# Optimization experiments

Measured on AMD Instinct MI355X. Metric: run time of the kernel, lower is better.

The kernel has to match this reference:

```python
"""Hybrid parallel-head-group decoder trunk (Hymba-style integration), DEPTH layers.

Each layer: adaLN(c) -> pre-RMSNorm -> ONE combined input projection whose columns are
partitioned into three head groups (multi-head latent attention, Conformer convolution
module, chunked causal spatial-gating MLP), each with its own SiLU gate path ->
concatenation over head groups -> ONE output projection -> post-RMSNorm -> adaLN-gated
residual add.

Inputs:  x (BATCH, SEQ, D_MODEL) f32, c (BATCH, D_MODEL) f32, positions (BATCH, SEQ) int32,
         per-layer parameters stacked along a leading DEPTH axis.
Output:  (BATCH, SEQ, D_MODEL)
"""
import jax, jax.numpy as jnp
from jax import lax
import numpy as np

D_MODEL = 1024
BATCH = 4
SEQ = 8192
DEPTH = 2

D_MIX = D_MODEL
NORM_EPS = 1e-6
ATT_HEADS = 4
QK_NOPE_DIM = 128
QK_ROPE_DIM = 64
V_HEAD_DIM = 128
ATT_WIDTH = ATT_HEADS * V_HEAD_DIM
Q_LORA_RANK = D_MODEL // 4
KV_LORA_RANK = D_MODEL // 8
ROPE_THETA = 10000.0
Q_BLOCK = 128
CONV_WIDTH = D_MIX // 4
CONV_KERNEL = 31
SGU_WIDTH = D_MIX // 4
SGU_GROUPS = 4
SGU_GROUP_DIM = SGU_WIDTH // SGU_GROUPS
SGU_CHUNK = 128
IN_SPLITS = (Q_LORA_RANK, KV_LORA_RANK, QK_ROPE_DIM, ATT_WIDTH,
             CONV_WIDTH, CONV_WIDTH, CONV_WIDTH,
             SGU_WIDTH, SGU_WIDTH, SGU_WIDTH)
D_IN = Q_LORA_RANK + KV_LORA_RANK + QK_ROPE_DIM + ATT_WIDTH + 3 * CONV_WIDTH + 3 * SGU_WIDTH


def rms_norm(x, g):
    xf = x.astype(jnp.float32)
    y = xf * lax.rsqrt(jnp.mean(xf * xf, axis=-1, keepdims=True) + NORM_EPS)
    return (y * g.astype(jnp.float32)).astype(x.dtype)


def layer_norm(x, g, b):
    xf = x.astype(jnp.float32)
    mu = jnp.mean(xf, axis=-1, keepdims=True)
    var = jnp.mean(jnp.square(xf - mu), axis=-1, keepdims=True)
    y = (xf - mu) * lax.rsqrt(var + NORM_EPS)
    return (y * g.astype(jnp.float32) + b.astype(jnp.float32)).astype(x.dtype)


def apply_rope(x, cos, sin):
    half = x.shape[-1] // 2
    x1, x2 = x[..., :half], x[..., half:]
    return jnp.concatenate([x1 * cos - x2 * sin, x2 * cos + x1 * sin], axis=-1)


def mla_mixer(q_lat, kv_lat, k_rope, positions, q_norm_g, w_uq, kv_norm_g, w_ukv):
    """Causal multi-head latent attention; returns (B, S, ATT_WIDTH)."""
    B, S, _ = q_lat.shape
    q = (rms_norm(q_lat, q_norm_g) @ w_uq).reshape(B, S, ATT_HEADS, QK_NOPE_DIM + QK_ROPE_DIM)
    q_nope, q_rope = q[..., :QK_NOPE_DIM], q[..., QK_NOPE_DIM:]
    kv = (rms_norm(kv_lat, kv_norm_g) @ w_ukv).reshape(B, S, ATT_HEADS, QK_NOPE_DIM + V_HEAD_DIM)
    k_nope, v = kv[..., :QK_NOPE_DIM], kv[..., QK_NOPE_DIM:]
    inv_freq = ROPE_THETA ** (-jnp.arange(0, QK_ROPE_DIM, 2, dtype=jnp.float32) / QK_ROPE_DIM)
    ang = positions.astype(jnp.float32)[..., None] * inv_freq
    cos, sin = jnp.cos(ang).astype(q.dtype), jnp.sin(ang).astype(q.dtype)
    q_rope = apply_rope(q_rope, cos[:, :, None, :], sin[:, :, None, :])
    k_rope = apply_rope(k_rope, cos, sin)
    scale = (QK_NOPE_DIM + QK_ROPE_DIM) ** -0.5
    nb = S // Q_BLOCK
    qn_blocks = q_nope.reshape(B, nb, Q_BLOCK, ATT_HEADS, QK_NOPE_DIM).transpose(1, 0, 2, 3, 4)
    qr_blocks = q_rope.reshape(B, nb, Q_BLOCK, ATT_HEADS, QK_ROPE_DIM).transpose(1, 0, 2, 3, 4)
    k_pos = jnp.arange(S)

    def one_block(args):
        qn, qr, blk = args
        s = (jnp.einsum('bqhd,bkhd->bhqk', qn, k_nope)
             + jnp.einsum('bqhr,bkr->bhqk', qr, k_rope)).astype(jnp.float32) * scale
        q_pos = blk * Q_BLOCK + jnp.arange(Q_BLOCK)
        s = jnp.where(k_pos[None, :] <= q_pos[:, None], s, -jnp.inf)
        p = jax.nn.softmax(s, axis=-1).astype(v.dtype)
        return jnp.einsum('bhqk,bkhd->bqhd', p, v)

    out = lax.map(one_block, (qn_blocks, qr_blocks, jnp.arange(nb)))
    return out.transpose(1, 0, 2, 3, 4).reshape(B, S, ATT_WIDTH)


def conv_mixer(a, b, conv_w, conv_b, ln_g, ln_b, w_pw2):
    """Conformer conv module: GLU -> causal depthwise conv(31) -> LayerNorm -> swish -> pointwise."""
    h = a * jax.nn.sigmoid(b)
    h = lax.conv_general_dilated(
        h, conv_w[:, None, :].astype(h.dtype), window_strides=(1,),
        padding=[(CONV_KERNEL - 1, 0)],
        dimension_numbers=('NWC', 'WIO', 'NWC'),
        feature_group_count=CONV_WIDTH) + conv_b
    h = jax.nn.silu(layer_norm(h, ln_g, ln_b))
    return h @ w_pw2


def sgu_mixer(u, v, ln_g, ln_b, w_s, b_s):
    """gMLP spatial gating in causal chunks of SGU_CHUNK positions: u * (W_s v + b)."""
    u = jax.nn.gelu(u, approximate=False)
    v = layer_norm(jax.nn.gelu(v, approximate=False), ln_g, ln_b)
    B, S, _ = v.shape
    nc = S // SGU_CHUNK
    v = v.reshape(B, nc, SGU_CHUNK, SGU_GROUPS, SGU_GROUP_DIM)
    causal = jnp.tril(jnp.ones((SGU_CHUNK, SGU_CHUNK), dtype=bool))
    w = jnp.where(causal[None], w_s, jnp.zeros_like(w_s))
    sv = jnp.einsum('gts,bnsgc->bntgc', w, v) + b_s.T[None, None, :, :, None]
    return u * sv.reshape(B, S, SGU_WIDTH)


def hybrid_layer(x, c, positions, w_ada, b_ada, g_pre, g_post, w_in, q_norm_g, w_uq,
                 kv_norm_g, w_ukv, conv_w, conv_b, conv_ln_g, conv_ln_b, w_pw2,
                 sgu_ln_g, sgu_ln_b, w_s, b_s, w_out):
    mod = jax.nn.silu(c) @ w_ada + b_ada
    shift, scale, gate = jnp.split(mod, 3, axis=-1)
    h = rms_norm(x, g_pre) * (1 + scale[:, None, :]) + shift[:, None, :]
    z = h @ w_in
    (q_lat, kv_lat, k_rope, g_att, conv_a, conv_b_in, g_conv,
     sgu_u, sgu_v, g_sgu) = jnp.split(z, np.cumsum(IN_SPLITS)[:-1].tolist(), axis=-1)
    y_att = mla_mixer(q_lat, kv_lat, k_rope, positions, q_norm_g, w_uq, kv_norm_g, w_ukv)
    y_conv = conv_mixer(conv_a, conv_b_in, conv_w, conv_b, conv_ln_g, conv_ln_b, w_pw2)
    y_sgu = sgu_mixer(sgu_u, sgu_v, sgu_ln_g, sgu_ln_b, w_s, b_s)
    y = jnp.concatenate([y_att * jax.nn.silu(g_att),
                         y_conv * jax.nn.silu(g_conv),
                         y_sgu * jax.nn.silu(g_sgu)], axis=-1) @ w_out
    return x + gate[:, None, :] * rms_norm(y, g_post)


def setup_inputs(seed: int = 0) -> dict:
    key = jax.random.key(seed)
    ks = jax.random.split(key, 32)
    f32 = jnp.float32
    L = DEPTH

    def nrm(k, shape, s):
        return jax.random.normal(k, shape, f32) * s

    def gain(k, shape):
        return 1.0 + 0.02 * jax.random.normal(k, shape, f32)

    b_ada = jnp.concatenate([nrm(ks[3], (L, D_MODEL), 0.02),
                             nrm(ks[4], (L, D_MODEL), 0.02),
                             gain(ks[5], (L, D_MODEL))], axis=-1)
    return {
        "x": jax.random.normal(ks[0], (BATCH, SEQ, D_MODEL), f32),
        "c": jax.random.normal(ks[1], (BATCH, D_MODEL), f32),
        "positions": jnp.tile(jnp.arange(SEQ, dtype=jnp.int32)[None, :], (BATCH, 1)),
        "w_ada": nrm(ks[2], (L, D_MODEL, 3 * D_MODEL), 0.1 * D_MODEL ** -0.5),
        "b_ada": b_ada,
        "g_pre": gain(ks[6], (L, D_MODEL)),
        "g_post": gain(ks[7], (L, D_MODEL)),
        "w_in": nrm(ks[8], (L, D_MODEL, D_IN), D_MODEL ** -0.5),
        "q_norm_g": gain(ks[9], (L, Q_LORA_RANK)),
        "w_uq": nrm(ks[10], (L, Q_LORA_RANK, ATT_HEADS * (QK_NOPE_DIM + QK_ROPE_DIM)), Q_LORA_RANK ** -0.5),
        "kv_norm_g": gain(ks[11], (L, KV_LORA_RANK)),
        "w_ukv": nrm(ks[12], (L, KV_LORA_RANK, ATT_HEADS * (QK_NOPE_DIM + V_HEAD_DIM)), KV_LORA_RANK ** -0.5),
        "conv_w": nrm(ks[13], (L, CONV_KERNEL, CONV_WIDTH), CONV_KERNEL ** -0.5),
        "conv_b": nrm(ks[14], (L, CONV_WIDTH), 0.02),
        "conv_ln_g": gain(ks[15], (L, CONV_WIDTH)),
        "conv_ln_b": nrm(ks[16], (L, CONV_WIDTH), 0.02),
        "w_pw2": nrm(ks[17], (L, CONV_WIDTH, CONV_WIDTH), CONV_WIDTH ** -0.5),
        "sgu_ln_g": gain(ks[18], (L, SGU_WIDTH)),
        "sgu_ln_b": nrm(ks[19], (L, SGU_WIDTH), 0.02),
        "w_s": nrm(ks[20], (L, SGU_GROUPS, SGU_CHUNK, SGU_CHUNK), SGU_CHUNK ** -0.5),
        "b_s": gain(ks[21], (L, SGU_GROUPS, SGU_CHUNK)),
        "w_out": nrm(ks[22], (L, D_MIX, D_MODEL), D_MIX ** -0.5),
    }


def reference(x, c, positions, w_ada, b_ada, g_pre, g_post, w_in, q_norm_g, w_uq,
              kv_norm_g, w_ukv, conv_w, conv_b, conv_ln_g, conv_ln_b, w_pw2,
              sgu_ln_g, sgu_ln_b, w_s, b_s, w_out):
    for l in range(DEPTH):
        x = hybrid_layer(x, c, positions, w_ada[l], b_ada[l], g_pre[l], g_post[l], w_in[l],
                         q_norm_g[l], w_uq[l], kv_norm_g[l], w_ukv[l], conv_w[l], conv_b[l],
                         conv_ln_g[l], conv_ln_b[l], w_pw2[l], sgu_ln_g[l], sgu_ln_b[l],
                         w_s[l], b_s[l], w_out[l])
    return x
```

## Files before the change

kernel.hip:

```cpp
#include <hip/hip_runtime.h>
#include <hip/hip_cooperative_groups.h>
#include <cstdio>
#include <cstdint>
namespace cg = cooperative_groups;

#ifndef MK_N_LAUNCHES
#define MK_N_LAUNCHES 1
#endif

#define LAS __attribute__((address_space(3)))
#ifndef PROBE_MASK
#define PROBE_MASK 0
#endif
#ifndef PHMASK
#define PHMASK 0xff
#endif
#define PHEN(k) (((PHMASK) >> (k)) & 1)
typedef unsigned short bf16_t;
typedef short bf16x8 __attribute__((ext_vector_type(8)));
typedef short s16x4 __attribute__((ext_vector_type(4)));
typedef float f32x2 __attribute__((ext_vector_type(2)));
typedef float f32x4 __attribute__((ext_vector_type(4)));
typedef float f32x16 __attribute__((ext_vector_type(16)));
typedef unsigned u32x2 __attribute__((ext_vector_type(2)));
// ... 340 lines not shown
          pmax = fmaxf(__uint_as_float(rr[0]), __uint_as_float(rr[1])); }
        float alpha = 1.f;
        if (!__all(pmax - m_run <= THR)) {
            const float mn = fmaxf(m_run, pmax); alpha = __builtin_amdgcn_exp2f(m_run - mn); m_run = mn;
            if (hi == 0) wsf[r32] = alpha;
            asm volatile("s_waitcnt lgkmcnt(0)" ::: "memory");
#pragma unroll
            for (int d = 0; d < 4; ++d)
#pragma unroll
                for (int r = 0; r < 16; ++r) o[d][r] *= wsf[crow(r, hi)];
            asm volatile("s_waitcnt lgkmcnt(0)" ::: "memory");
        }
#pragma unroll
        for (int r = 0; r < 16; ++r) { p0[r] = __builtin_amdgcn_exp2f(p0[r] - m_run); p1[r] = __builtin_amdgcn_exp2f(p1[r] - m_run); }
        float ps = 0.f;
#pragma unroll
        for (int r = 0; r < 16; ++r) ps += p0[r];
#pragma unroll
        for (int r = 0; r < 16; ++r) ps += p1[r];
        { auto rr = __builtin_amdgcn_permlane32_swap(__float_as_uint(ps), __float_as_uint(ps), false, false);
          ps = __uint_as_float(rr[0]) + __uint_as_float(rr[1]); }
        l_run = l_run * alpha + ps;
        bf16x8 pa0, pa1, pa2, pa3;
#define PK4(P, B_, OUT) do { unsigned a0 = cvtpk(P[B_ + 0], P[B_ + 1]), a1 = cvtpk(P[B_ + 2], P[B_ + 3]); \
        unsigned b0 = cvtpk(P[B_ + 4], P[B_ + 5]), b1 = cvtpk(P[B_ + 6], P[B_ + 7]); \
        auto r0 = __builtin_amdgcn_permlane32_swap(a0, b0, false, false); auto r1 = __builtin_amdgcn_permlane32_swap(a1, b1, false, false); \
        u32x4 w = {r0[0], r1[0], r0[1], r1[1]}; OUT = *reinterpret_cast<bf16x8*>(&w); } while (0)
        PK4(p0, 0, pa0); PK4(p0, 8, pa1); PK4(p1, 0, pa2); PK4(p1, 8, pa3);
#undef PK4
        SBAR();
        pv_tile(o, vb0 + sl_cur, pa0, pa1, pa2, pa3);
        { const int tmp = sl_cur; sl_cur = sl_n1; sl_n1 = sl_n2; sl_n2 = tmp; }
    }
    if (hi == 0) wsf[32 + r32] = l_run;
    asm volatile("s_waitcnt lgkmcnt(0)" ::: "memory");
    const size_t mrow0 = (size_t)b * SEQ + q0 + wid * 32;
#pragma unroll
    for (int r = 0; r < 16; ++r) { const int orow = crow(r, hi); const float rl = 1.f / wsf[32 + orow]; const size_t m = mrow0 + orow;
#pragma unroll
        for (int d0 = 0; d0 < 4; ++d0) { const int col = h * DV + d0 * 32 + r32;
            const float g = bf2f(Z[m * DINP + ZC_GATT + col]);
            const float v = o[d0][r] * rl * siluf_(g);
            const float vn = xor1_f(v);
            if ((r32 & 1) == 0) *(unsigned*)(YCAT + m * DM + col) = cvtpk(v, vn); } }
    asm volatile("s_waitcnt vmcnt(0) lgkmcnt(0)\n\ts_barrier" ::: "memory");
#undef DMA_TILE
}

__device__ __forceinline__ void attn_unit3(int b, int h, int qb, const bf16_t* Q, const unsigned char* KN, const unsigned char* KR, const unsigned char* VI,
                                           const bf16_t* Z, bf16_t* YCAT, char* shm, const int tid) {
    const int lane = tid & 63, r32 = lane & 31, hi = lane >> 5; const int wid = __builtin_amdgcn_readfirstlane(tid >> 6);
    const int q0 = qb * 256, NT = 4 * (qb + 1);
    const int bh = b * NH + h;
    const unsigned lds0 = (unsigned)(uintptr_t)shm;
    LAS float* wsf = (LAS float*)((LAS char*)shm + LDS_WS) + wid * 64;
    LAS float* wsh = wsf + 4 * hi;
    const unsigned char* knsrc = KN + (size_t)bh * (SEQ / 64) * 16384 + wid * 1024 + lane * 16;
    const unsigned char* krsrc = KR + (size_t)b * (SEQ / 64) * 8192 + wid * 1024 + lane * 16;
    const unsigned char* vsrc = VI + (size_t)bh * (SEQ / 64) * 16384 + wid * 1024 + lane * 16;
#define DMA_TILE(t, slot) do { const unsigned d_ = (unsigned)__builtin_amdgcn_readfirstlane(lds0 + (slot) + wid * 1024); \
        glds16(knsrc + (size_t)(t) * 16384, d_); glds16(knsrc + (size_t)(t) * 16384 + 8192, d_ + 8192); glds16(krsrc + (size_t)(t) * 8192, d_ + 16384); \
        glds16(vsrc + (size_t)(t) * 16384, d_ + VOFF); glds16(vsrc + (size_t)(t) * 16384 + 8192, d_ + VOFF + 8192); } while (0)
    const bf16_t* Qw = Q + ((size_t)(bh * SEQ + q0 + wid * 32 + r32)) * DQK;
    bf16x8 qr[12];
#pragma unroll
    for (int d0 = 0; d0 < 12; ++d0) qr[d0] = *(const bf16x8*)(Qw + d0 * 16 + hi * 8);
#pragma unroll
    for (int d0 = 0; d0 < 12; ++d0) asm volatile("" : "+v"(qr[d0]));
    asm volatile("s_waitcnt vmcnt(0)" ::: "memory");
    DMA_TILE(0, 0);
    float m_run = -1e30f, l_run = 0.f; f32x16 o[4];
#pragma unroll
    for (int d = 0; d < 4; ++d) o[d] = f32x16{};
    const LAS char* shm3 = (const LAS char*)shm;
    const int vb0 = (int)lds0 + VOFF + v_rd_base(lane);
    const int qabs = q0 + wid * 32 + r32;
    f32x16 sA, sB; bf16x8 pa0, pa1; float pmaxN = 0.f;

#define MF(acc, a_, b_) acc = __builtin_amdgcn_mfma_f32_32x32x16_bf16(a_, b_, acc, 0, 0, 0)
#define DMAP(on_, i_, t_, slot_) do { if (on_) { const unsigned d_ = (unsigned)__builtin_amdgcn_readfirstlane(lds0 + (slot_) + wid * 1024); \
        if ((i_) == 0) glds16(knsrc + (size_t)(t_) * 16384, d_); else if ((i_) == 1) glds16(knsrc + (size_t)(t_) * 16384 + 8192, d_ + 8192); \
        else if ((i_) == 2) glds16(krsrc + (size_t)(t_) * 8192, d_ + 16384); else if ((i_) == 3) glds16(vsrc + (size_t)(t_) * 16384, d_ + VOFF); \
        else glds16(vsrc + (size_t)(t_) * 16384 + 8192, d_ + VOFF + 8192); } } while (0)
#define KLD1(dst, kp_, d0) dst = *(const LAS bf16x8*)(kp_ + (d0) * 2048)
#define MASKH(S, T_, hf_) do { if ((T_) >= NT - 4) { const float NEG = -__builtin_inff(); const int kb_ = 64 * (T_) + 32 * (hf_) + 4 * hi; \
        _Pragma("unroll") for (int r = 0; r < 16; ++r) { const int kv = kb_ + (r & 3) + 8 * (r >> 2); if (kv > qabs) S[r] = NEG; } } } while (0)
#define ROWMAX_FIN(mx0, mx1, out) do { float m_ = fmaxf(mx0, mx1); auto rr_ = __builtin_amdgcn_permlane32_swap(__float_as_uint(m_), __float_as_uint(m_), false, false); \
        out = fmaxf(__uint_as_float(rr_[0]), __uint_as_float(rr_[1])); } while (0)
#define DECIDE(pmax_) do { if (!__all((pmax_) - m_run <= THR)) { const float mn_ = fmaxf(m_run, (pmax_)); const float al_ = __builtin_amdgcn_exp2f(m_run - mn_); m_run = mn_; l_run *= al_; \
        if (hi == 0) wsf[r32] = al_; asm volatile("s_waitcnt lgkmcnt(0)" ::: "memory"); \
        _Pragma("unroll") for (int d_ = 0; d_ < 4; ++d_) _Pragma("unroll") for (int r = 0; r < 16; ++r) o[d_][r] *= wsh[(r & 3) + 8 * (r >> 2)]; \
        asm volatile("s_waitcnt lgkmcnt(0)" ::: "memory"); } } while (0)
#define PK4(P, B_, OUT) do { unsigned a0_ = cvtpk(P[B_ + 0], P[B_ + 1]), a1_ = cvtpk(P[B_ + 2], P[B_ + 3]); \
        unsigned b0_ = cvtpk(P[B_ + 4], P[B_ + 5]), b1_ = cvtpk(P[B_ + 6], P[B_ + 7]); \
        auto r0_ = __builtin_amdgcn_permlane32_swap(a0_, b0_, false, false); auto r1_ = __builtin_amdgcn_permlane32_swap(a1_, b1_, false, false); \
        u32x4 w_ = {r0_[0], r1_[0], r0_[1], r1_[1]}; OUT = *reinterpret_cast<bf16x8*>(&w_); } while (0)
#define SMC2(S, i) do { const float e0_ = __builtin_amdgcn_exp2f(S[i] - m_run), e1_ = __builtin_amdgcn_exp2f(S[(i) + 1] - m_run); S[i] = e0_; S[(i) + 1] = e1_; ps0 += e0_; ps1 += e1_; } while (0)
#define SMFIN() do { float ps_ = ps0 + ps1; auto rr_ = __builtin_amdgcn_permlane32_swap(__float_as_uint(ps_), __float_as_uint(ps_), false, false); \
        l_run += __uint_as_float(rr_[0]) + __uint_as_float(rr_[1]); } while (0)
#define TRRD(dst, off) asm volatile("ds_read_b64_tr_b16 %0, %1 offset:%2" : "=&v"(dst) : "v"(vb_), "i"(off) : "memory")
#define TRRD4(P_, d0, hf_) do { constexpr int b_ = v_rd_off(d0, 2 * (hf_), 0); TRRD(P_##l0, b_); TRRD(P_##h0, b_ + 2048); TRRD(P_##l1, b_ + 4096); TRRD(P_##h1, b_ + 6144); } while (0)
#define VF(P_, k) (bf16x8){P_##l##k[0], P_##l##k[1], P_##l##k[2], P_##l##k[3], P_##h##k[0], P_##h##k[1], P_##h##k[2], P_##h##k[3]}
#define LGK(n) asm volatile("s_waitcnt lgkmcnt(" #n ")" ::: "memory")
#define RMC2(S, j) do { mx0 = __builtin_fmaxf(__builtin_fmaxf(mx0, S[j]), S[(j) + 1]); } while (0)
#define RMC4(S, j) do { RMC2(S, j); RMC2(S, (j) + 2); } while (0)

#define HSTEP(SX, SY, T_, HF, TN, HFN, has_next_, dma_on_) do { \
        float ps0 = 0.f, ps1 = 0.f; \
        if (has_next_) { \
            const LAS char* kp_ = shm3 + ((HFN) == 0 ? sl_n1 : sl_cur) + hi * 1024 + r32 * 16 + (HFN) * 512; bf16x8 k0, k1, k2, k3; \
            SY = f32x16{}; \
            KLD1(k0, kp_, 0); KLD1(k1, kp_, 1); KLD1(k2, kp_, 2); KLD1(k3, kp_, 3); SBAR(); \
            MF(SY, k0, qr[0]); SMC2(SX, 0); SBAR(); KLD1(k0, kp_, 4); DMAP(dma_on_, 0, (T_) + 2, sl_n2); SBAR(); \
            MF(SY, k1, qr[1]); SMC2(SX, 2); SBAR(); KLD1(k1, kp_, 5); DMAP(dma_on_, 1, (T_) + 2, sl_n2); SBAR(); \
            MF(SY, k2, qr[2]); SMC2(SX, 4); SBAR(); KLD1(k2, kp_, 6); DMAP(dma_on_, 2, (T_) + 2, sl_n2); SBAR(); \
            MF(SY, k3, qr[3]); SMC2(SX, 6); SBAR(); KLD1(k3, kp_, 7); DMAP(dma_on_, 3, (T_) + 2, sl_n2); SBAR(); \
            MF(SY, k0, qr[4]); SMC2(SX, 8); SBAR(); KLD1(k0, kp_, 8); DMAP(dma_on_, 4, (T_) + 2, sl_n2); SBAR(); \
            MF(SY, k1, qr[5]); SMC2(SX, 10); SBAR(); KLD1(k1, kp_, 9); SBAR(); \
            MF(SY, k2, qr[6]); SMC2(SX, 12); SBAR(); KLD1(k2, kp_, 10); SBAR(); \
            MF(SY, k3, qr[7]); SMC2(SX, 14); SBAR(); KLD1(k3, kp_, 11); SBAR(); \
            MF(SY, k0, qr[8]); PK4(SX, 0, pa0); SBAR(); \
            MF(SY, k1, qr[9]); PK4(SX, 8, pa1); SBAR(); \
            MF(SY, k2, qr[10]); SMFIN(); SBAR(); \
            MF(SY, k3, qr[11]); SBAR(); \
        } else { \
            _Pragma("unroll") for (int i_ = 0; i_ < 16; i_ += 2) SMC2(SX, i_); \
            PK4(SX, 0, pa0); PK4(SX, 8, pa1); SMFIN(); SBAR(); \
        } \
        { const int vb_ = vb0 + sl_cur; s16x4 Al0, Al1, Ah0, Ah1, Bl0, Bl1, Bh0, Bh1, Cl0, Cl1, Ch0, Ch1; \
          float mx0 = -__builtin_inff(); \
          TRRD4(A, 0, HF); TRRD4(B, 1, HF); TRRD4(C, 2, HF); SBAR(); \
          if (has_next_) MASKH(SY, TN, HFN); \
          SBAR(); LGK(8); SBAR(); \
          MF(o[0], pa0, VF(A, 0)); if (has_next_) { RMC4(SY, 0); } SBAR(); MF(o[0], pa1, VF(A, 1)); if (has_next_) { RMC4(SY, 4); } SBAR(); \
          TRRD4(A, 3, HF); LGK(8); SBAR(); \
          MF(o[1], pa0, VF(B, 0)); if (has_next_) { RMC4(SY, 8); } SBAR(); MF(o[1], pa1, VF(B, 1)); if (has_next_) { RMC4(SY, 12); } SBAR(); \
          LGK(4); SBAR(); \
          MF(o[2], pa0, VF(C, 0)); MF(o[2], pa1, VF(C, 1)); SBAR(); \
          LGK(0); SBAR(); \
          MF(o[3], pa0, VF(A, 0)); MF(o[3], pa1, VF(A, 1)); SBAR(); \
          const float mx1 = mx0; \
          if (has_next_) { ROWMAX_FIN(mx0, mx1, pmaxN); DECIDE(pmaxN); } } \
    } while (0)

    int sl_cur = 0, sl_n1 = SLOT, sl_n2 = 2 * SLOT;
    asm volatile("s_waitcnt vmcnt(0) lgkmcnt(0)\n\ts_barrier" ::: "memory");
    DMA_TILE(1, SLOT);
    { const LAS char* kp_ = shm3 + hi * 1024 + r32 * 16; bf16x8 ka, kb;
      sA = f32x16{};
      KLD1(ka, kp_, 0); KLD1(kb, kp_, 1); SBAR();
#pragma unroll
      for (int d2 = 0; d2 < 12; d2 += 2) {
          MF(sA, ka, qr[d2]); SBAR(); if (d2 + 2 < 12) KLD1(ka, kp_, d2 + 2); SBAR();
          MF(sA, kb, qr[d2 + 1]); SBAR(); if (d2 + 3 < 12) KLD1(kb, kp_, d2 + 3); SBAR(); } }
    MASKH(sA, 0, 0);
    { float mx0 = -__builtin_inff();
#pragma unroll
      for (int j = 0; j < 16; j += 2) RMC2(sA, j);
      ROWMAX_FIN(mx0, mx0, pmaxN); DECIDE(pmaxN); }
    for (int T = 0; T < NT; ++T) {
        HSTEP(sA, sB, T, 0, T, 1, true, false);
        const bool more = T + 1 < NT;
        if (more) {
            asm volatile("s_waitcnt vmcnt(0) lgkmcnt(0)\n\ts_barrier" ::: "memory");
        }
        HSTEP(sB, sA, T, 1, T + 1, 0, more, (T + 2 < NT));
        { const int tmp_ = sl_cur; sl_cur = sl_n1; sl_n1 = sl_n2; sl_n2 = tmp_; }
    }
    if (hi == 0) wsf[32 + r32] = l_run;
    asm volatile("s_waitcnt lgkmcnt(0)" ::: "memory");
    { int r32e = r32, hie = hi; asm volatile("" : "+v"(r32e), "+v"(hie));
      const LAS float* wse = wsf + 32 + 4 * hie;
      const size_t mrow0 = (size_t)b * SEQ + q0 + wid * 32 + 4 * hie;
      const bf16_t* zp = Z + mrow0 * DINP + ZC_GATT + h * DV + r32e; bf16_t* yp = YCAT + mrow0 * DM + h * DV + r32e;
#pragma unroll
      for (int r = 0; r < 16; ++r) { const int cr = (r & 3) + 8 * (r >> 2); const float rl = __builtin_amdgcn_rcpf(wse[cr]);
#pragma unroll
          for (int d0 = 0; d0 < 4; ++d0) {
              const float g = bf2f(zp[(size_t)cr * DINP + d0 * 32]);
              const float v = o[d0][r] * rl * siluf_(g);
// ... 228 lines not shown
            }
            if (sub == 0) {
            } else if (sub == 1 && PHEN(3)) {
                TID_HERE(); PHASE_ROOTS();
                const float* qng = (const float*)ARG(I_QNG) + l * QLR; const float* kvng = (const float*)ARG(I_KVNG) + l * KVLR;
                const float* cw = (const float*)ARG(I_CONVW) + (size_t)l * CK * CW; const float* cb = (const float*)ARG(I_CONVB) + l * CW;
                const float* clg = (const float*)ARG(I_CLNG) + l * CW; const float* clb = (const float*)ARG(I_CLNB) + l * CW;
                const float* slg = (const float*)ARG(I_SLNG) + l * SW; const float* slb = (const float*)ARG(I_SLNB) + l * SW;
                LAS float* glu = (LAS float*)lds;
                LAS float* cvo = (LAS float*)(lds + 63488);
                LAS bf16_t* sgv = (LAS bf16_t*)(lds + 63488 + 32768);
                for (int tt = vcu; tt < MTOK / 32; tt += G) {
                    const int b = tt >> 8, s0 = (tt & 255) * 32; const size_t m0 = (size_t)b * SEQ + s0;
#pragma unroll
                    for (int pass = 0; pass < 4; ++pass) { const int r = pass * 16 + (tid >> 5), c8 = (tid & 31) * 8;
                        if (r < 62) { const int s = s0 - 30 + r; f32x4 g0 = {0.f, 0.f, 0.f, 0.f}, g1 = {0.f, 0.f, 0.f, 0.f};
                            if (s >= 0) { const bf16_t* zr = Zb + ((size_t)b * SEQ + s) * DINP;
                                const u32x4 a = *(const u32x4*)(zr + ZC_CA + c8), g = *(const u32x4*)(zr + ZC_CB + c8);
                                g0[0] = lo_bf(a.x) * sigmoidf_(lo_bf(g.x)); g0[1] = hi_bf(a.x) * sigmoidf_(hi_bf(g.x)); g0[2] = lo_bf(a.y) * sigmoidf_(lo_bf(g.y)); g0[3] = hi_bf(a.y) * sigmoidf_(hi_bf(g.y));
                                g1[0] = lo_bf(a.z) * sigmoidf_(lo_bf(g.z)); g1[1] = hi_bf(a.z) * sigmoidf_(hi_bf(g.z)); g1[2] = lo_bf(a.w) * sigmoidf_(lo_bf(g.w)); g1[3] = hi_bf(a.w) * sigmoidf_(hi_bf(g.w)); }
                            *(LAS f32x4*)(glu + r * 256 + c8) = g0; *(LAS f32x4*)(glu + r * 256 + c8 + 4) = g1; } }
                    for (int i = 0; i < 4; ++i) { const int tl = 4 * wave + i; const size_t m = m0 + tl; const int s = s0 + tl; const bf16_t* zr = Zb + m * DINP;
                        {
                            const u32x2 z = *(const u32x2*)(zr + ZC_Q + 4 * lane); const float x0 = lo_bf(z.x), x1 = hi_bf(z.x), x2 = lo_bf(z.y), x3 = hi_bf(z.y);
                            const float rstd = rsqrtf(wave_sum((x0 * x0 + x1 * x1) + (x2 * x2 + x3 * x3)) * (1.f / QLR) + EPS);
                            const f32x4 g = *(const f32x4*)(qng + 4 * lane);
                            u32x2 w; w.x = cvtpk(x0 * rstd * g.x, x1 * rstd * g.y); w.y = cvtpk(x2 * rstd * g.z, x3 * rstd * g.w);
                            *(u32x2*)(QLN + m * 256 + 4 * lane) = w; }
                        {
                            float x0 = 0.f, x1 = 0.f, x2 = 0.f, x3 = 0.f;
                            if (lane < 32) { const u32x2 z = *(const u32x2*)(zr + ZC_KV + 4 * lane); x0 = lo_bf(z.x); x1 = hi_bf(z.x); x2 = lo_bf(z.y); x3 = hi_bf(z.y); }
                            const float rstd = rsqrtf(wave_sum((x0 * x0 + x1 * x1) + (x2 * x2 + x3 * x3)) * (1.f / KVLR) + EPS);
                            const f32x4 g = *(const f32x4*)(kvng + 4 * (lane & 31));
                            u32x2 w; w.x = cvtpk(x0 * rstd * g.x, x1 * rstd * g.y); w.y = cvtpk(x2 * rstd * g.z, x3 * rstd * g.w);
                            *(u32x2*)(KVLN + m * 256 + 4 * lane) = w; }
                        if (lane < 32) {
                            const float x1 = bf2f(zr[ZC_KR + lane]), x2 = bf2f(zr[ZC_KR + 32 + lane]);
                            const float c = cs_t[m * 32 + lane], sn = sn_t[m * 32 + lane];
                            const size_t off = ((size_t)(b * (SEQ / 64) + (s >> 6))) * 8192 + (lane >> 2) * 1024 + (s & 63) * 16 + (lane & 3) * 4;
                            *(unsigned*)(KRb + off) = cvtpk(x1 * c - x2 * sn, x2 * c + x1 * sn); }
                        {
                            const u32x2 z = *(const u32x2*)(zr + ZC_SV + 4 * lane);
                            const float x0 = geluf_(lo_bf(z.x)), x1 = geluf_(hi_bf(z.x)), x2 = geluf_(lo_bf(z.y)), x3 = geluf_(hi_bf(z.y));
                            const float mean = wave_sum((x0 + x1) + (x2 + x3)) * (1.f / SW);
                            const float d0 = x0 - mean, d1 = x1 - mean, d2 = x2 - mean, d3 = x3 - mean;
                            const float rstd = rsqrtf(wave_sum((d0 * d0 + d1 * d1) + (d2 * d2 + d3 * d3)) * (1.f / SW) + EPS);
                            const f32x4 g = *(const f32x4*)(slg + 4 * lane), bb = *(const f32x4*)(slb + 4 * lane);
                            u32x2 w; w.x = cvtpk(d0 * rstd * g.x + bb.x, d1 * rstd * g.y + bb.y); w.y = cvtpk(d2 * rstd * g.z + bb.z, d3 * rstd * g.w + bb.w);
                            *(LAS u32x2*)(sgv + tl * 256 + 4 * lane) = w; }
                    }
                    __syncthreads();
                    { const int c = tid & 255, half = tid >> 8; float w[CK];
#pragma unroll
                      for (int j = 0; j < CK; ++j) w[j] = cw[j * CW + c];
                      const float bias = cb[c];
                      for (int g4 = 0; g4 < 4; ++g4) { const int tb = 16 * half + 4 * g4; float v[34];
#pragma unroll
                          for (int k = 0; k < 34; ++k) v[k] = glu[(tb + k) * 256 + c];
#pragma unroll
                          for (int i = 0; i < 4; ++i) { float a = bias;
#pragma unroll
                              for (int j = 0; j < CK; ++j) a += w[j] * v[i + j];
                              cvo[(tb + i) * 256 + c] = a; } } }
                    __syncthreads();
                    for (int i = 0; i < 4; ++i) { const int tl = 4 * wave + i; const size_t m = m0 + tl;
                        const f32x4 xv = *(const LAS f32x4*)(cvo + tl * 256 + 4 * lane);
                        const float mean = wave_sum((xv.x + xv.y) + (xv.z + xv.w)) * (1.f / CW);
                        const float d0 = xv.x - mean, d1 = xv.y - mean, d2 = xv.z - mean, d3 = xv.w - mean;
                        const float rstd = rsqrtf(wave_sum((d0 * d0 + d1 * d1) + (d2 * d2 + d3 * d3)) * (1.f / CW) + EPS);
                        const f32x4 g = *(const f32x4*)(clg + 4 * lane), bb = *(const f32x4*)(clb + 4 * lane);
                        u32x2 w; w.x = cvtpk(siluf_(d0 * rstd * g.x + bb.x), siluf_(d1 * rstd * g.y + bb.y)); w.y = cvtpk(siluf_(d2 * rstd * g.z + bb.z), siluf_(d3 * rstd * g.w + bb.w));
                        *(u32x2*)(CONVH + m * 256 + 4 * lane) = w; }
                    { const int c = tid & 255, half = tid >> 8; unsigned pk[8];
#pragma unroll
                      for (int k = 0; k < 8; ++k) { const unsigned lo = sgv[(16 * half + 2 * k) * 256 + c], hi2 = sgv[(16 * half + 2 * k + 1) * 256 + c]; pk[k] = lo | (hi2 << 16); }
                      bf16_t* dst = SGVT + ((size_t)(m0 >> 7) * 256 + c) * 128 + (s0 & 127) + 16 * half;
                      *(u32x4*)dst = (u32x4){pk[0], pk[1], pk[2], pk[3]}; *(u32x4*)(dst + 8) = (u32x4){pk[4], pk[5], pk[6], pk[7]}; }
                    __syncthreads();
                }
            } else if (sub == 2 && PHEN(4)) {
                TID_HERE(); PHASE_ROOTS();
                { const bf16_t* WsM = (const bf16_t*)(ws + WS_WSM) + (size_t)l * SG * SCH * SCH; const float* bs = (const float*)ARG(I_BS) + l * SG * SCH;
                  const int r32 = lane & 31, hi = lane >> 5, gq = wave >> 1, th = wave & 1;
                  for (int ck_ = vcu; ck_ < (MTOK / SCH) * (1 + ((PROBE_MASK >> 9) & 1)); ck_ += G) { const int ck = ck_ % (MTOK / SCH);
                      f32x16 acc[2][2];
#pragma unroll
                      for (int a = 0; a < 2; ++a)
#pragma unroll
                          for (int bq = 0; bq < 2; ++bq) acc[a][bq] = f32x16{};
                      const bf16_t* Ab = WsM + ((size_t)gq * SCH + 64 * th + r32) * SCH + 8 * hi;
                      const bf16_t* Bb = SGVT + ((size_t)ck * 256 + gq * 64 + r32) * SCH + 8 * hi;
#pragma unroll
                      for (int ks = 0; ks < 8; ++ks) {
                          const bf16x8 a0 = *(const bf16x8*)(Ab + 16 * ks), a1 = *(const bf16x8*)(Ab + 32 * SCH + 16 * ks);
                          const bf16x8 b0 = *(const bf16x8*)(Bb + 16 * ks), b1 = *(const bf16x8*)(Bb + 32 * SCH + 16 * ks);
                          acc[0][0] = __builtin_amdgcn_mfma_f32_32x32x16_bf16(a0, b0, acc[0][0], 0, 0, 0);
                          acc[0][1] = __builtin_amdgcn_mfma_f32_32x32x16_bf16(a0, b1, acc[0][1], 0, 0, 0);
                          acc[1][0] = __builtin_amdgcn_mfma_f32_32x32x16_bf16(a1, b0, acc[1][0], 0, 0, 0);
                          acc[1][1] = __builtin_amdgcn_mfma_f32_32x32x16_bf16(a1, b1, acc[1][1], 0, 0, 0);
                      }
#pragma unroll
                      for (int rb = 0; rb < 2; ++rb)
#pragma unroll
                          for (int r = 0; r < 16; ++r) { const int t = 64 * th + 32 * rb + crow(r, hi); const size_t m = (size_t)ck * SCH + t; const float bt = bs[gq * SCH + t];
#pragma unroll
                              for (int cbk = 0; cbk < 2; ++cbk) { const int col = gq * 64 + 32 * cbk + r32;
                                  const float uu = geluf_(bf2f(Zb[m * DINP + ZC_SU + col])), gs = siluf_(bf2f(Zb[m * DINP + ZC_GS + col]));
                                  const float v = (acc[rb][cbk][r] + bt) * uu * gs;
                                  const float vn = xor1_f(v);
                                  if ((r32 & 1) == 0) *(unsigned*)(YCAT + m * DM + 768 + col) = cvtpk(v, vn); } }
                  } }
            } else if (sub == 3 && PHEN(5)) {
                TID_HERE(); PHASE_ROOTS();
                const int nun = (NB * NH * 32 + G - 1) / G;
#pragma nounroll
                for (int i = 0; i < nun; ++i) {
                    const int u_ = vcu + i * G;
                    int bh = u_ >> 5, qb = 31 - (u_ & 31);
                    if (G == 256) { bh = vcu >> 4; qb = (i == 0) ? 31 - (vcu & 15) : (vcu & 15); }
                    if (bh < NB * NH) att::attn_unit3(bh >> 2, bh & 3, qb, Qb, KNb, KRb, VIb, Zb, YCAT, (char*)lds, tid);
                }
            } else if (sub == 5 && PHEN(7)) {
                TID_HERE(); PHASE_ROOTS();
                const float* xsrc = (l == 0) ? x_in : (const float*)outp;
                const float* gpost = (const float*)ARG(I_GPOST) + l * DM;
                const float* modl = mod + (size_t)l * 4 * 3072; const float* mod1 = mod + (size_t)4 * 3072; const float* gp1 = (const float*)ARG(I_GPRE) + DM;
                for (int grp = gw; grp < MTOK / 4; grp += NGW) { const int m0 = grp * 4, b = m0 >> 13;
                    u32x2 yv[4][4]; f32x4 xv[4][4];
#pragma unroll
                    for (int k = 0; k < 4; ++k) { const u32x2* yr = (const u32x2*)(Y16 + (size_t)(m0 + k) * DM) + lane; const f32x4* xr = (const f32x4*)(xsrc + (size_t)(m0 + k) * DM) + lane;
#pragma unroll
                        for (int j = 0; j < 4; ++j) { yv[k][j] = yr[64 * j]; xv[k][j] = xr[64 * j]; } }
                    f32x4 pg[4];
#pragma unroll
                    for (int j = 0; j < 4; ++j) { const int c = 4 * lane + 256 * j; pg[j] = *(const f32x4*)(modl + (size_t)b * 3072 + 2 * DM + c) * *(const f32x4*)(gpost + c); }
                    float rstd2[4];
#pragma unroll
                    for (int k = 0; k < 4; ++k) { float ss = 0.f; f32x4 y[4];
#pragma unroll
                        for (int j = 0; j < 4; ++j) { y[j] = (f32x4){lo_bf(yv[k][j].x), hi_bf(yv[k][j].x), lo_bf(yv[k][j].y), hi_bf(yv[k][j].y)};
                            ss += (y[j].x * y[j].x + y[j].y * y[j].y) + (y[j].z * y[j].z + y[j].w * y[j].w); }
                        const float rstd = rsqrtf(wave_sum(ss) * (1.f / DM) + EPS);
                        f32x4* orow = (f32x4*)(outp + (size_t)(m0 + k) * DM) + lane; float ss2 = 0.f;
#pragma unroll
                        for (int j = 0; j < 4; ++j) { xv[k][j] = xv[k][j] + (y[j] * rstd) * pg[j]; orow[64 * j] = xv[k][j];
                            ss2 += (xv[k][j].x * xv[k][j].x + xv[k][j].y * xv[k][j].y) + (xv[k][j].z * xv[k][j].z + xv[k][j].w * xv[k][j].w); }
                        rstd2[k] = rsqrtf(wave_sum(ss2) * (1.f / DM) + EPS); }
                    if (l == 0) {
                        f32x4 pa[4], pb[4];
#pragma unroll
                        for (int j = 0; j < 4; ++j) { const int c = 4 * lane + 256 * j;
                            pb[j] = *(const f32x4*)(mod1 + (size_t)b * 3072 + c);
                            pa[j] = *(const f32x4*)(gp1 + c) * (*(const f32x4*)(mod1 + (size_t)b * 3072 + DM + c) + 1.f); }
#pragma unroll
                        for (int k = 0; k < 4; ++k) { u32x2* o8 = (u32x2*)(Hb + (size_t)(m0 + k) * DM) + lane;
#pragma unroll
                            for (int j = 0; j < 4; ++j) { const f32x4 hv = (xv[k][j] * rstd2[k]) * pa[j] + pb[j];
                                u32x2 w; w.x = cvtpk(hv.x, hv.y); w.y = cvtpk(hv.z, hv.w); o8[64 * j] = w; } }
                    }
                }
            }
        }
        { bool again = false;
          if (rep == 0 && PROBE_MASK != 0) { if (ph == 1) again = (PROBE_MASK >> 6) & 1; else if (ph >= 2) { const int sub_ = (ph - 2) % 6, l_ = (ph - 2) / 6; again = ((PROBE_MASK >> sub_) & 1) && !(sub_ == 5 && l_ == 1); } }
          if (again) rep = 1; else { rep = 0; ++ph; } }
        if (ph < ph_hi) { if (ph_lo < 0) grid.sync(); else xcd_barrier(xbar); }
    }
}

extern "C" void kernel_launch(void* const* d_in, const int* in_sizes, int n_in, void* d_out, int out_size, void* d_ws, size_t ws_size, hipStream_t stream) {
    static int grid = 0;
    if (grid == 0) {
        if (n_in != 22 || in_sizes[0] != MTOK * DM || out_size != MTOK * DM || ws_size < WS_END) {
            fprintf(stderr, "kernel_launch: unexpected shapes (n_in %d, in0 %d, out %d, ws %zu); nothing launched\n", n_in, n_in > 0 ? in_sizes[0] : -1, out_size, ws_size); grid = -1; return; }
        int dev = 0, cus = 0, per_cu = 0;
        (void)hipGetDevice(&dev); (void)hipDeviceGetAttribute(&cus, hipDeviceAttributeMultiprocessorCount, dev);
        if (hipFuncSetAttribute((const void*)hymba_fwd, hipFuncAttributeMaxDynamicSharedMemorySize, LDS_BYTES) != hipSuccess) { fprintf(stderr, "kernel_launch: hipFuncSetAttribute failed\n"); grid = -1; return; }
        if (hipOccupancyMaxActiveBlocksPerMultiprocessor(&per_cu, (const void*)hymba_fwd, NTHREADS, LDS_BYTES) != hipSuccess || per_cu < 1) { fprintf(stderr, "kernel_launch: occupancy query says %d blocks per CU\n", per_cu); per_cu = 1; }
        (void)hipGetLastError();
        grid = cus > 0 ? cus : 256;
    }
    if (grid < 0) return;
    (void)hipMemsetAsync((char*)d_ws + WS_CTL, 0, CTL_BYTES, stream);
    Args a{};
    for (int i = 0; i < 22; ++i) a.in[i] = d_in[i];
    a.out = (float*)d_out; a.ws = (unsigned char*)d_ws;
#if MK_N_LAUNCHES == 1
    a.ph_lo = 0; a.ph_hi = N_PHASES;
    { void* kargs[] = {&a};
      hipError_t e = hipLaunchCooperativeKernel((const void*)hymba_fwd, dim3(grid), dim3(NTHREADS), kargs, LDS_BYTES, stream);
      if (e != hipSuccess) fprintf(stderr, "cooperative launch failed: %s (grid %d)\n", hipGetErrorString(e), grid); }
#else
    for (int ph = 0; ph < N_PHASES; ++ph) { a.ph_lo = ph; a.ph_hi = ph + 1; void* kargs[] = {&a};
        hipError_t e = hipLaunchCooperativeKernel((const void*)hymba_fwd, dim3(grid), dim3(NTHREADS), kargs, LDS_BYTES, stream);
        if (e != hipSuccess) { fprintf(stderr, "launch %d failed: %s (grid %d)\n", ph, hipGetErrorString(e), grid); break; } }
#endif
}
```

Measured before the change: 1.923 ms.

## Stage SGU gate products in LDS and write coalesced output rows

```diff
diff --git a/kernel.hip b/kernel.hip
--- a/kernel.hip
+++ b/kernel.hip
@@ -446,7 +446,14 @@
         if ((i_) == 0) glds16(knsrc + (size_t)(t_) * 16384, d_); else if ((i_) == 1) glds16(knsrc + (size_t)(t_) * 16384 + 8192, d_ + 8192); \
         else if ((i_) == 2) glds16(krsrc + (size_t)(t_) * 8192, d_ + 16384); else if ((i_) == 3) glds16(vsrc + (size_t)(t_) * 16384, d_ + VOFF); \
         else glds16(vsrc + (size_t)(t_) * 16384 + 8192, d_ + VOFF + 8192); } } while (0)
+#ifndef ATT_EXP
+#define ATT_EXP 0
+#endif
+#if ATT_EXP & 1
+#define KLD1(dst, kp_, d0) do { dst = *(const LAS bf16x8*)(kp_ + (d0) * 2048); bf16x8 dmy_; asm volatile("ds_read_b128 %0, %1 offset:%2" : "=v"(dmy_) : "v"((int)(uintptr_t)(kp_)), "i"(((d0) * 2048) & 0xffff) : "memory"); asm volatile("" :: "v"(dmy_)); } while (0)
+#else
 #define KLD1(dst, kp_, d0) dst = *(const LAS bf16x8*)(kp_ + (d0) * 2048)
+#endif
 #define MASKH(S, T_, hf_) do { if ((T_) >= NT - 4) { const float NEG = -__builtin_inff(); const int kb_ = 64 * (T_) + 32 * (hf_) + 4 * hi; \
         _Pragma("unroll") for (int r = 0; r < 16; ++r) { const int kv = kb_ + (r & 3) + 8 * (r >> 2); if (kv > qabs) S[r] = NEG; } } } while (0)
 #define ROWMAX_FIN(mx0, mx1, out) do { float m_ = fmaxf(mx0, mx1); auto rr_ = __builtin_amdgcn_permlane32_swap(__float_as_uint(m_), __float_as_uint(m_), false, false); \
@@ -459,7 +466,13 @@
         unsigned b0_ = cvtpk(P[B_ + 4], P[B_ + 5]), b1_ = cvtpk(P[B_ + 6], P[B_ + 7]); \
         auto r0_ = __builtin_amdgcn_permlane32_swap(a0_, b0_, false, false); auto r1_ = __builtin_amdgcn_permlane32_swap(a1_, b1_, false, false); \
         u32x4 w_ = {r0_[0], r1_[0], r0_[1], r1_[1]}; OUT = *reinterpret_cast<bf16x8*>(&w_); } while (0)
+#if ATT_EXP & 2
+#define SMC2(S, i) do { const float e0_ = __builtin_amdgcn_exp2f(S[i] - m_run), e1_ = __builtin_amdgcn_exp2f(S[(i) + 1] - m_run); \
+        float x0_ = __builtin_amdgcn_exp2f(S[i] - l_run), x1_ = __builtin_amdgcn_exp2f(S[(i) + 1] - l_run); x0_ += x1_; asm volatile("" :: "v"(x0_)); \
+        S[i] = e0_; S[(i) + 1] = e1_; ps0 += e0_; ps1 += e1_; } while (0)
+#else
 #define SMC2(S, i) do { const float e0_ = __builtin_amdgcn_exp2f(S[i] - m_run), e1_ = __builtin_amdgcn_exp2f(S[(i) + 1] - m_run); S[i] = e0_; S[(i) + 1] = e1_; ps0 += e0_; ps1 += e1_; } while (0)
+#endif
 #define SMFIN() do { float ps_ = ps0 + ps1; auto rr_ = __builtin_amdgcn_permlane32_swap(__float_as_uint(ps_), __float_as_uint(ps_), false, false); \
         l_run += __uint_as_float(rr_[0]) + __uint_as_float(rr_[1]); } while (0)
 #define TRRD(dst, off) asm volatile("ds_read_b64_tr_b16 %0, %1 offset:%2" : "=&v"(dst) : "v"(vb_), "i"(off) : "memory")
@@ -854,33 +867,61 @@
                 TID_HERE(); PHASE_ROOTS();
                 { const bf16_t* WsM = (const bf16_t*)(ws + WS_WSM) + (size_t)l * SG * SCH * SCH; const float* bs = (const float*)ARG(I_BS) + l * SG * SCH;
                   const int r32 = lane & 31, hi = lane >> 5, gq = wave >> 1, th = wave & 1;
+                  constexpr int UP = 528;
+                  LAS unsigned char* ub = (LAS unsigned char*)lds;
                   for (int ck_ = vcu; ck_ < (MTOK / SCH) * (1 + ((PROBE_MASK >> 9) & 1)); ck_ += G) { const int ck = ck_ % (MTOK / SCH);
+                      const size_t mc = (size_t)ck * SCH;
+                      const bf16_t* Wb = WsM + ((size_t)gq * SCH + 64 * th + r32) * SCH + 8 * hi;
+                      const bf16_t* Vb = SGVT + ((size_t)ck * 256 + gq * 64 + r32) * SCH + 8 * hi;
+                      bf16x8 wf[2][4], vf[2][4];
+#pragma unroll
+                      for (int ks = 0; ks < 4; ++ks) { wf[0][ks] = *(const bf16x8*)(Wb + 16 * ks); wf[1][ks] = *(const bf16x8*)(Wb + 32 * SCH + 16 * ks);
+                                                       vf[0][ks] = *(const bf16x8*)(Vb + 16 * ks); vf[1][ks] = *(const bf16x8*)(Vb + 32 * SCH + 16 * ks); }
+#pragma unroll
+                      for (int p = 0; p < 8; ++p) { const int idx = p * NTHREADS + tid, t = idx >> 5, c8 = (idx & 31) * 8;
+                          const u32x4 uu = *(const u32x4*)(Zb + (mc + t) * DINP + ZC_SU + c8), gg = *(const u32x4*)(Zb + (mc + t) * DINP + ZC_GS + c8);
+                          u32x4 o;
+                          o.x = cvtpk(geluf_(lo_bf(uu.x)) * siluf_(lo_bf(gg.x)), geluf_(hi_bf(uu.x)) * siluf_(hi_bf(gg.x)));
+                          o.y = cvtpk(geluf_(lo_bf(uu.y)) * siluf_(lo_bf(gg.y)), geluf_(hi_bf(uu.y)) * siluf_(hi_bf(gg.y)));
+                          o.z = cvtpk(geluf_(lo_bf(uu.z)) * siluf_(lo_bf(gg.z)), geluf_(hi_bf(uu.z)) * siluf_(hi_bf(gg.z)));
+                          o.w = cvtpk(geluf_(lo_bf(uu.w)) * siluf_(lo_bf(gg.w)), geluf_(hi_bf(uu.w)) * siluf_(hi_bf(gg.w)));
+                          *(LAS u32x4*)(ub + t * UP + c8 * 2) = o; }
                       f32x16 acc[2][2];
 #pragma unroll
                       for (int a = 0; a < 2; ++a)
 #pragma unroll
                           for (int bq = 0; bq < 2; ++bq) acc[a][bq] = f32x16{};
-                      const bf16_t* Ab = WsM + ((size_t)gq * SCH + 64 * th + r32) * SCH + 8 * hi;
-                      const bf16_t* Bb = SGVT + ((size_t)ck * 256 + gq * 64 + r32) * SCH + 8 * hi;
-#pragma unroll
-                      for (int ks = 0; ks < 8; ++ks) {
-                          const bf16x8 a0 = *(const bf16x8*)(Ab + 16 * ks), a1 = *(const bf16x8*)(Ab + 32 * SCH + 16 * ks);
-                          const bf16x8 b0 = *(const bf16x8*)(Bb + 16 * ks), b1 = *(const bf16x8*)(Bb + 32 * SCH + 16 * ks);
-                          acc[0][0] = __builtin_amdgcn_mfma_f32_32x32x16_bf16(a0, b0, acc[0][0], 0, 0, 0);
-                          acc[0][1] = __builtin_amdgcn_mfma_f32_32x32x16_bf16(a0, b1, acc[0][1], 0, 0, 0);
-                          acc[1][0] = __builtin_amdgcn_mfma_f32_32x32x16_bf16(a1, b0, acc[1][0], 0, 0, 0);
-                          acc[1][1] = __builtin_amdgcn_mfma_f32_32x32x16_bf16(a1, b1, acc[1][1], 0, 0, 0);
+#pragma unroll
+                      for (int kh = 0; kh < 2; ++kh) {
+#pragma unroll
+                          for (int ks = 0; ks < 4; ++ks) {
+                              acc[0][0] = __builtin_amdgcn_mfma_f32_32x32x16_bf16(vf[0][ks], wf[0][ks], acc[0][0], 0, 0, 0);
+                              acc[0][1] = __builtin_amdgcn_mfma_f32_32x32x16_bf16(vf[0][ks], wf[1][ks], acc[0][1], 0, 0, 0);
+                              acc[1][0] = __builtin_amdgcn_mfma_f32_32x32x16_bf16(vf[1][ks], wf[0][ks], acc[1][0], 0, 0, 0);
+                              acc[1][1] = __builtin_amdgcn_mfma_f32_32x32x16_bf16(vf[1][ks], wf[1][ks], acc[1][1], 0, 0, 0);
+                          }
+                          if (kh == 0) {
+#pragma unroll
+                              for (int ks = 0; ks < 4; ++ks) { wf[0][ks] = *(const bf16x8*)(Wb + 64 + 16 * ks); wf[1][ks] = *(const bf16x8*)(Wb + 32 * SCH + 64 + 16 * ks);
+                                                               vf[0][ks] = *(const bf16x8*)(Vb + 64 + 16 * ks); vf[1][ks] = *(const bf16x8*)(Vb + 32 * SCH + 64 + 16 * ks); }
+                          }
                       }
-#pragma unroll
-                      for (int rb = 0; rb < 2; ++rb)
-#pragma unroll
-                          for (int r = 0; r < 16; ++r) { const int t = 64 * th + 32 * rb + crow(r, hi); const size_t m = (size_t)ck * SCH + t; const float bt = bs[gq * SCH + t];
-#pragma unroll
-                              for (int cbk = 0; cbk < 2; ++cbk) { const int col = gq * 64 + 32 * cbk + r32;
-                                  const float uu = geluf_(bf2f(Zb[m * DINP + ZC_SU + col])), gs = siluf_(bf2f(Zb[m * DINP + ZC_GS + col]));
-                                  const float v = (acc[rb][cbk][r] + bt) * uu * gs;
-                                  const float vn = xor1_f(v);
-                                  if ((r32 & 1) == 0) *(unsigned*)(YCAT + m * DM + 768 + col) = cvtpk(v, vn); } }
+                      __syncthreads();
+#pragma unroll
+                      for (int rb = 0; rb < 2; ++rb) { const int t = 64 * th + 32 * rb + r32; const float bt = bs[gq * SCH + t];
+#pragma unroll
+                          for (int cb = 0; cb < 2; ++cb)
+#pragma unroll
+                              for (int q4 = 0; q4 < 4; ++q4) { LAS u32x2* p = (LAS u32x2*)(ub + t * UP + (gq * 64 + 32 * cb + 8 * q4 + 4 * hi) * 2);
+                                  const u32x2 up = *p; u32x2 w;
+                                  w.x = cvtpk((acc[cb][rb][4 * q4 + 0] + bt) * lo_bf(up.x), (acc[cb][rb][4 * q4 + 1] + bt) * hi_bf(up.x));
+                                  w.y = cvtpk((acc[cb][rb][4 * q4 + 2] + bt) * lo_bf(up.y), (acc[cb][rb][4 * q4 + 3] + bt) * hi_bf(up.y));
+                                  *p = w; } }
+                      __syncthreads();
+#pragma unroll
+                      for (int p = 0; p < 8; ++p) { const int idx = p * NTHREADS + tid, t = idx >> 5, c8 = (idx & 31) * 8;
+                          *(u32x4*)(YCAT + (mc + t) * DM + 768 + c8) = *(const LAS u32x4*)(ub + t * UP + c8 * 2); }
+                      __syncthreads();
                   } }
             } else if (sub == 3 && PHEN(5)) {
                 TID_HERE(); PHASE_ROOTS();
@@ -934,7 +975,7 @@
             }
         }
         { bool again = false;
-          if (rep == 0 && PROBE_MASK != 0) { if (ph == 1) again = (PROBE_MASK >> 6) & 1; else if (ph >= 2) { const int sub_ = (ph - 2) % 6, l_ = (ph - 2) / 6; again = ((PROBE_MASK >> sub_) & 1) && !(sub_ == 5 && l_ == 1); } }
+          if (rep == 0 && PROBE_MASK != 0) { if (ph == 0) again = (PROBE_MASK >> 7) & 1; else if (ph == 1) again = (PROBE_MASK >> 6) & 1; else if (ph >= 2) { const int sub_ = (ph - 2) % 6, l_ = (ph - 2) / 6; again = ((PROBE_MASK >> sub_) & 1) && !(sub_ == 5 && l_ == 1); } }
           if (again) rep = 1; else { rep = 0; ++ph; } }
         if (ph < ph_hi) { if (ph_lo < 0) grid.sync(); else xcd_barrier(xbar); }
     }
```

After: 1.840 ms. -4.4%, faster.
